# Optimization experiments

Measured on AMD Instinct MI355X. Metric: run time of the kernel, lower is better.

The kernel has to match this reference:

```python
"""Two-layer interleaved hybrid decoder trunk (Griffin RG-LRU / Mamba-2 SSD + SwiGLU + per-layer embeddings).

Layer i uses token mixer (i mod 2): 0 -> RG-LRU recurrent block (Hawk/Griffin), 1 -> Mamba-2 SSD mixer.
Each layer: h += mixer(rmsnorm(h)); h += swiglu(rmsnorm(h)); h += sigmoid(rmsnorm(h) W_g) * (p[i] W_p).
A final RMSNorm is applied.

Inputs:  x (BATCH, SEQ, D_MODEL) float32, p (DEPTH, BATCH, SEQ, 256) float32, plus weights.
Output:  (BATCH, SEQ, D_MODEL).
"""
import math
import jax, jax.numpy as jnp
from jax import lax

D_MODEL = 2048
BATCH = 4
SEQ = 2048
DEPTH = 2

N_MIXERS = 2
N_LAYERS_A = (DEPTH + 1) // 2
N_LAYERS_B = DEPTH // 2
NORM_EPS = 1e-6
PLE_DIM = 256
D_FF = -(-8 * D_MODEL // (3 * 256)) * 256
LRU_WIDTH = D_MODEL
LRU_HEADS = 8
LRU_BLOCK = LRU_WIDTH // LRU_HEADS
CONV_WIDTH = 4
LRU_C = 8.0
SSD_EXPAND = 2
SSD_INNER = SSD_EXPAND * D_MODEL
SSD_HEAD_DIM = 64
SSD_HEADS = SSD_INNER // SSD_HEAD_DIM
SSD_GROUPS = 8
SSD_HEADS_PER_GROUP = SSD_HEADS // SSD_GROUPS
SSD_STATE = 128
SSD_CHUNK = 128
SSD_CONV_DIM = SSD_INNER + 2 * SSD_GROUPS * SSD_STATE
SSD_IN_DIM = SSD_INNER + SSD_CONV_DIM + SSD_HEADS
SSD_NORM_GROUP = SSD_INNER // SSD_GROUPS


def rmsnorm(x, g):
    xf = x.astype(jnp.float32)
    y = xf * lax.rsqrt(jnp.mean(xf * xf, axis=-1, keepdims=True) + NORM_EPS)
    return (y * g.astype(jnp.float32)).astype(x.dtype)


def causal_dwconv(x, w, b):
    W = w.shape[0]
    S = x.shape[1]
    xp = jnp.pad(x, ((0, 0), (W - 1, 0), (0, 0)))
    y = b + xp[:, 0:S] * w[0]
    for k in range(1, W):
        y = y + xp[:, k:k + S] * w[k]
    return y


def _lin_combine(c1, c2):
    a1, b1 = c1
    a2, b2 = c2
    return (a1 * a2, a2 * b1 + b2)


def rglru_mixer(u, w_in, conv_w, conv_b, w_gate_r, b_gate_r, w_gate_i, b_gate_i, lam, w_out):
    bsz, S, _ = u.shape
    xy = u @ w_in
    xr, yg = jnp.split(xy, 2, axis=-1)
    yg = jax.nn.gelu(yg, approximate=True)
    xr = causal_dwconv(xr, conv_w, conv_b)
    xb = xr.reshape(bsz, S, LRU_HEADS, LRU_BLOCK)
    r = jax.nn.sigmoid(jnp.einsum('bshi,hij->bshj', xb, w_gate_r) + b_gate_r).reshape(bsz, S, LRU_WIDTH)
    i = jax.nn.sigmoid(jnp.einsum('bshi,hij->bshj', xb, w_gate_i) + b_gate_i).reshape(bsz, S, LRU_WIDTH)
    log_a = -LRU_C * r.astype(jnp.float32) * jax.nn.softplus(-lam.astype(jnp.float32))
    a = jnp.exp(log_a)
    mult = jnp.sqrt(-jnp.expm1(2.0 * log_a))
    bterm = mult * (i * xr).astype(jnp.float32)
    _, hs = lax.associative_scan(_lin_combine, (a, bterm), axis=1)
    y = hs.astype(u.dtype) * yg
    return y @ w_out


def segsum(x):
    T = x.shape[-1]
    cs = jnp.cumsum(x, axis=-1)
    diff = cs[..., :, None] - cs[..., None, :]
    mask = jnp.tril(jnp.ones((T, T), dtype=bool))
    return jnp.where(mask, diff, -jnp.inf)


def ssd_scan(x, dt, A, Bm, Cm):
    b, S, H, P = x.shape
    L = SSD_CHUNK
    nc = S // L
    G, E, N = SSD_GROUPS, SSD_HEADS_PER_GROUP, SSD_STATE
    X = (x * dt[..., None]).reshape(b, nc, L, G, E, P)
    Adt = (A * dt).reshape(b, nc, L, G, E).transpose(0, 3, 4, 1, 2)
    Bc = Bm.reshape(b, nc, L, G, N)
    Cc = Cm.reshape(b, nc, L, G, N)
    A_cs = jnp.cumsum(Adt, axis=-1)
    Lmat = jnp.exp(segsum(Adt))
    CB = jnp.einsum('bclgn,bcsgn->bgcls', Cc, Bc)
    scores = CB[:, :, None] * Lmat
    y_diag = jnp.einsum('bgecls,bcsgep->bclgep', scores, X)
    decay_states = jnp.exp(A_cs[..., -1:] - A_cs)
    states = jnp.einsum('bclgn,bgecl,bclgep->bcgepn', Bc, decay_states, X)
    states = jnp.concatenate([jnp.zeros_like(states[:, :1]), states], axis=1)
    chunk_tot = jnp.pad(A_cs[..., -1], ((0, 0), (0, 0), (0, 0), (1, 0)))
    decay_chunk = jnp.exp(segsum(chunk_tot))
    states_in = jnp.einsum('bgezc,bcgepn->bzgepn', decay_chunk, states)[:, :-1]
    y_off = jnp.einsum('bclgn,bcgepn,bgecl->bclgep', Cc, states_in, jnp.exp(A_cs))
    return (y_diag + y_off).reshape(b, S, H, P)


def ssd_mixer(u, w_in, conv_w, conv_b, dt_bias, a_log, d_skip, norm_g, w_out):
    b, S, _ = u.shape
    G, N = SSD_GROUPS, SSD_STATE
    zxbcdt = u @ w_in
    z = zxbcdt[..., :SSD_INNER]
    xbc = zxbcdt[..., SSD_INNER:SSD_INNER + SSD_CONV_DIM]
    dt = zxbcdt[..., SSD_INNER + SSD_CONV_DIM:]
    xbc = jax.nn.silu(causal_dwconv(xbc, conv_w, conv_b))
    xs = xbc[..., :SSD_INNER].reshape(b, S, SSD_HEADS, SSD_HEAD_DIM).astype(jnp.float32)
    Bm = xbc[..., SSD_INNER:SSD_INNER + G * N].reshape(b, S, G, N).astype(jnp.float32)
    Cm = xbc[..., SSD_INNER + G * N:].reshape(b, S, G, N).astype(jnp.float32)
    dt = jax.nn.softplus(dt.astype(jnp.float32) + dt_bias.astype(jnp.float32))
    A = -jnp.exp(a_log.astype(jnp.float32))
    y = ssd_scan(xs, dt, A, Bm, Cm)
    y = y + d_skip.astype(jnp.float32)[:, None] * xs
    y = y.reshape(b, S, SSD_INNER) * jax.nn.silu(z.astype(jnp.float32))
    yg = y.reshape(b, S, SSD_GROUPS, SSD_NORM_GROUP)
    yg = yg * lax.rsqrt(jnp.mean(yg * yg, axis=-1, keepdims=True) + NORM_EPS)
    y = (yg.reshape(b, S, SSD_INNER) * norm_g.astype(jnp.float32)).astype(u.dtype)
    return y @ w_out


def swiglu(u, w_gate, w_up, w_down):
    return (jax.nn.silu(u @ w_gate) * (u @ w_up)) @ w_down


def setup_inputs(seed: int = 0) -> dict:
    key = jax.random.key(seed)
    ks = jax.random.split(key, 32)
    f32 = jnp.float32
    nrm = lambda k, shape, scale: jax.random.normal(k, shape, f32) * scale
    gain = lambda k, shape: 1.0 + 0.02 * jax.random.normal(k, shape, f32)
    x = jax.random.normal(ks[0], (BATCH, SEQ, D_MODEL), f32)
    p = jax.random.normal(ks[1], (DEPTH, BATCH, SEQ, PLE_DIM), f32)
    norm_mix_g = gain(ks[2], (DEPTH, D_MODEL))
    norm_ffn_g = gain(ks[3], (DEPTH, D_MODEL))
    norm_ple_g = gain(ks[4], (DEPTH, D_MODEL))
    final_norm_g = gain(ks[5], (D_MODEL,))
    a_w_in = nrm(ks[6], (N_LAYERS_A, D_MODEL, 2 * LRU_WIDTH), D_MODEL ** -0.5)
    a_conv_w = nrm(ks[7], (N_LAYERS_A, CONV_WIDTH, LRU_WIDTH), CONV_WIDTH ** -0.5)
    a_conv_b = nrm(ks[8], (N_LAYERS_A, LRU_WIDTH), 0.01)
    a_w_gate_r = nrm(ks[9], (N_LAYERS_A, LRU_HEADS, LRU_BLOCK, LRU_BLOCK), LRU_BLOCK ** -0.5)
    a_b_gate_r = nrm(ks[10], (N_LAYERS_A, LRU_HEADS, LRU_BLOCK), 0.01)
    a_w_gate_i = nrm(ks[11], (N_LAYERS_A, LRU_HEADS, LRU_BLOCK, LRU_BLOCK), LRU_BLOCK ** -0.5)
    a_b_gate_i = nrm(ks[12], (N_LAYERS_A, LRU_HEADS, LRU_BLOCK), 0.01)
    u_a = jax.random.uniform(ks[13], (N_LAYERS_A, LRU_WIDTH), f32, 0.9, 0.999)
    s_a = u_a ** (1.0 / LRU_C)
    a_lambda = jnp.log(s_a) - jnp.log1p(-s_a)
    a_w_out = nrm(ks[14], (N_LAYERS_A, LRU_WIDTH, D_MODEL), LRU_WIDTH ** -0.5)
    b_w_in = nrm(ks[15], (N_LAYERS_B, D_MODEL, SSD_IN_DIM), D_MODEL ** -0.5)
    b_conv_w = nrm(ks[16], (N_LAYERS_B, CONV_WIDTH, SSD_CONV_DIM), CONV_WIDTH ** -0.5)
    b_conv_b = nrm(ks[17], (N_LAYERS_B, SSD_CONV_DIM), 0.01)
    dt0 = jnp.exp(jax.random.uniform(ks[18], (N_LAYERS_B, SSD_HEADS), f32, math.log(1e-3), math.log(1e-1)))
    b_dt_bias = dt0 + jnp.log(-jnp.expm1(-dt0))
    b_a_log = jnp.log(jax.random.uniform(ks[19], (N_LAYERS_B, SSD_HEADS), f32, 1.0, 16.0))
    b_d_skip = 1.0 + 0.1 * jax.random.normal(ks[20], (N_LAYERS_B, SSD_HEADS), f32)
    b_norm_g = gain(ks[21], (N_LAYERS_B, SSD_INNER))
    b_w_out = nrm(ks[22], (N_LAYERS_B, SSD_INNER, D_MODEL), SSD_INNER ** -0.5)
    ffn_w_gate = nrm(ks[23], (DEPTH, D_MODEL, D_FF), D_MODEL ** -0.5)
    ffn_w_up = nrm(ks[24], (DEPTH, D_MODEL, D_FF), D_MODEL ** -0.5)
    ffn_w_down = nrm(ks[25], (DEPTH, D_FF, D_MODEL), D_FF ** -0.5)
    ple_w_proj = nrm(ks[26], (DEPTH, PLE_DIM, D_MODEL), PLE_DIM ** -0.5)
    ple_w_gate = nrm(ks[27], (DEPTH, D_MODEL, D_MODEL), D_MODEL ** -0.5)
    return {"x": x, "p": p, "norm_mix_g": norm_mix_g, "norm_ffn_g": norm_ffn_g,
            "norm_ple_g": norm_ple_g, "final_norm_g": final_norm_g,
            "a_w_in": a_w_in, "a_conv_w": a_conv_w, "a_conv_b": a_conv_b,
            "a_w_gate_r": a_w_gate_r, "a_b_gate_r": a_b_gate_r,
            "a_w_gate_i": a_w_gate_i, "a_b_gate_i": a_b_gate_i,
            "a_lambda": a_lambda, "a_w_out": a_w_out,
            "b_w_in": b_w_in, "b_conv_w": b_conv_w, "b_conv_b": b_conv_b,
            "b_dt_bias": b_dt_bias, "b_a_log": b_a_log, "b_d_skip": b_d_skip,
            "b_norm_g": b_norm_g, "b_w_out": b_w_out,
            "ffn_w_gate": ffn_w_gate, "ffn_w_up": ffn_w_up, "ffn_w_down": ffn_w_down,
            "ple_w_proj": ple_w_proj, "ple_w_gate": ple_w_gate}


def reference(x, p, norm_mix_g, norm_ffn_g, norm_ple_g, final_norm_g,
              a_w_in, a_conv_w, a_conv_b, a_w_gate_r, a_b_gate_r, a_w_gate_i, a_b_gate_i,
              a_lambda, a_w_out,
              b_w_in, b_conv_w, b_conv_b, b_dt_bias, b_a_log, b_d_skip, b_norm_g, b_w_out,
              ffn_w_gate, ffn_w_up, ffn_w_down, ple_w_proj, ple_w_gate):
    h = x
    for i in range(DEPTH):
        u = rmsnorm(h, norm_mix_g[i])
        j = i // N_MIXERS
        if i % N_MIXERS == 0:
            m = rglru_mixer(u, a_w_in[j], a_conv_w[j], a_conv_b[j], a_w_gate_r[j], a_b_gate_r[j],
                            a_w_gate_i[j], a_b_gate_i[j], a_lambda[j], a_w_out[j])
        else:
            m = ssd_mixer(u, b_w_in[j], b_conv_w[j], b_conv_b[j], b_dt_bias[j], b_a_log[j],
                          b_d_skip[j], b_norm_g[j], b_w_out[j])
        h = h + m
        h = h + swiglu(rmsnorm(h, norm_ffn_g[i]), ffn_w_gate[i], ffn_w_up[i], ffn_w_down[i])
        gate = jax.nn.sigmoid(rmsnorm(h, norm_ple_g[i]) @ ple_w_gate[i])
        h = h + gate * (p[i].astype(h.dtype) @ ple_w_proj[i])
    return rmsnorm(h, final_norm_g)
```

## Files before the change

kernel.hip:

```cpp
#include <hip/hip_runtime.h>
#include <hip/hip_cooperative_groups.h>
#include <cstdio>
#include <cstdint>
namespace cg = cooperative_groups;

#ifndef ONE_LAUNCH
#define ONE_LAUNCH 1
#endif

#define LAS __attribute__((address_space(3)))
typedef unsigned short bf16_t;
typedef short bf16x8 __attribute__((ext_vector_type(8)));
typedef float f32x4 __attribute__((ext_vector_type(4)));
typedef float f32x2 __attribute__((ext_vector_type(2)));
typedef unsigned u32x4 __attribute__((ext_vector_type(4)));
typedef unsigned u32x2 __attribute__((ext_vector_type(2)));
typedef unsigned long long ss_t;
__device__ __forceinline__ void ss_add(ss_t* p, float v) { (void)__hip_atomic_fetch_add(p, (ss_t)(v * 1048576.0f), __ATOMIC_RELAXED, __HIP_MEMORY_SCOPE_AGENT); }
__device__ __forceinline__ float ss_rstd(const ss_t* p) { return rsqrtf((float)(*p) * (1.0f / (1048576.0f * 2048.0f)) + 1e-6f); }

constexpr int T = 8192, D = 2048, SEQ = 2048, DFF = 5632, PLE = 256;
constexpr int SSD_INNER = 4096, SSD_CONV = 6144, SSD_IN = 10304, SSD_IN_PAD = 10496, SSD_H = 64;
constexpr float EPS = 1e-6f;

// ... 312 lines not shown
                for (int bj = 0; bj < 2; ++bj)
#pragma unroll
                    for (int n = 0; n < 2; ++n) { const size_t o = off + bj * 128 + n * 16; const u32x2 hw = *(const u32x2*)(HBi + o); const u32x2 pw = *(const u32x2*)(PP + o);
                        const f32x4 a = acc[ai][bj][m][n]; f32x4 r;
                        r[0] = bflo(hw.x) + fsigmoid(rr * a[0]) * bflo(pw.x); r[1] = bfhi(hw.x) + fsigmoid(rr * a[1]) * bfhi(pw.x); r[2] = bflo(hw.y) + fsigmoid(rr * a[2]) * bflo(pw.y); r[3] = bfhi(hw.y) + fsigmoid(rr * a[3]) * bfhi(pw.y);
                        acc[ai][bj][m][n] = r; sq += (r[0] * r[0] + r[1] * r[1]) + (r[2] * r[2] + r[3] * r[3]); }
                sq += __shfl_xor(sq, 16); sq += __shfl_xor(sq, 32); if (fq == 0) ss_add(SSo + row, sq);
                asm volatile("" ::: "memory"); }
        asm volatile("s_waitcnt vmcnt(0)" ::: "memory");
        unsigned* pc = cnt + 64 * u.pm;
        if (fr == 0 && fq == 0) (void)__hip_atomic_fetch_add(pc, 1u, __ATOMIC_RELAXED, __HIP_MEMORY_SCOPE_AGENT);
        { unsigned spins = 0; while ((unsigned)__builtin_amdgcn_readfirstlane((int)__hip_atomic_load(pc, __ATOMIC_RELAXED, __HIP_MEMORY_SCOPE_AGENT)) < 64u) { __builtin_amdgcn_s_sleep(2); if (++spins > (1u << 20)) break; } }
        asm volatile("" ::: "memory");
#pragma unroll
        for (int ai = 0; ai < 2; ++ai)
#pragma unroll
            for (int m = 0; m < 4; ++m) { const int row = row0 + ai * 128 + m * 16; const size_t off = (size_t)row * D + col0;
                const ss_t tot = __hip_atomic_load(SSo + row, __ATOMIC_RELAXED, __HIP_MEMORY_SCOPE_AGENT); const float rs = rsqrtf((float)tot * (1.0f / (1048576.0f * 2048.0f)) + 1e-6f);
#pragma unroll
                for (int bj = 0; bj < 2; ++bj)
#pragma unroll
                    for (int n = 0; n < 2; ++n) { const int c = bj * 128 + n * 16; const f32x4 g4 = *(const f32x4*)(gfin + col0 + c); *(f32x4*)(out + off + c) = acc[ai][bj][m][n] * rs * g4; } }
    }
};
struct EpiSsdIn {
    static constexpr bool PERM = true;
    bf16_t* Z; bf16_t* XB; const ss_t* SS;
    __device__ __forceinline__ void operator()(const f32x4 (&acc)[2][2][4][2], const Unit& u, int wr, int wc, int fr, int fq) const {
        const int row0 = u.pm * 256 + wr * 64 + fr;
        const bool isz = u.pn < 16; bf16_t* base = isz ? Z : XB; const int ldc = isz ? SSD_INNER : SSD_CONV; const int col0 = (isz ? u.pn : u.pn - 16) * 256 + wc * 32 + 8 * fq;
#pragma unroll
        for (int ai = 0; ai < 2; ++ai)
#pragma unroll
            for (int m = 0; m < 4; ++m) { bf16_t* rowp = base + (size_t)(row0 + ai * 128 + m * 16) * ldc + col0; const float rr = ss_rstd(SS + row0 + ai * 128 + m * 16);
#pragma unroll
                for (int bj = 0; bj < 2; ++bj) { const f32x4 v0 = acc[ai][bj][m][0] * rr, v1 = acc[ai][bj][m][1] * rr;
                    u32x4 w; w.x = cvt_pk_bf16(v0[0], v0[1]); w.y = cvt_pk_bf16(v0[2], v0[3]); w.z = cvt_pk_bf16(v1[0], v1[1]); w.w = cvt_pk_bf16(v1[2], v1[3]);
                    *(u32x4*)(rowp + bj * 128) = w; } }
    }
};
struct EpiDtPart {
    static constexpr bool PERM = true;
    float* DTP;
    __device__ __forceinline__ void operator()(const f32x4 (&acc)[2][2][4][2], const Unit& u, int wr, int wc, int fr, int fq) const {
        const int row0 = u.pm * 256 + wr * 64 + fr;
        if (wc < 2) { const int col0 = wc * 32 + 8 * fq;
#pragma unroll
            for (int ai = 0; ai < 2; ++ai)
#pragma unroll
                for (int m = 0; m < 4; ++m) { float* rowp = DTP + (size_t)(row0 + ai * 128 + m * 16) * SSD_H + col0; *(f32x4*)rowp = acc[ai][0][m][0]; *(f32x4*)(rowp + 4) = acc[ai][0][m][1]; } }
    }
};

__device__ __forceinline__ void xpose_item(const float* src, int ld, bf16_t* dst, int K, int k0, LAS float* scr, int lane, const float* gk, bool nts) {
    if (src) {
#pragma unroll 8
        for (int i = 0; i < 32; ++i) { const int kk = 2 * i + (lane >> 5); scr[kk * 33 + (lane & 31)] = __builtin_nontemporal_load(src + (size_t)(k0 + kk) * ld + (lane & 31)); }
    } else {
#pragma unroll 8
        for (int i = 0; i < 32; ++i) { const int kk = 2 * i + (lane >> 5); scr[kk * 33 + (lane & 31)] = 0.f; }
    }
    const int c = lane & 7;
    f32x4 g0 = (f32x4){1.f, 1.f, 1.f, 1.f}, g1 = g0;
    if (gk) { g0 = *(const f32x4*)(gk + k0 + 8 * c); g1 = *(const f32x4*)(gk + k0 + 8 * c + 4); }
    asm volatile("s_waitcnt lgkmcnt(0)" ::: "memory");
#pragma unroll
    for (int j = 0; j < 4; ++j) { const int n = (lane >> 3) + 8 * j; const LAS float* s = scr + (8 * c) * 33 + n;
        u32x4 o; o.x = cvt_pk_bf16(s[0 * 33] * g0[0], s[1 * 33] * g0[1]); o.y = cvt_pk_bf16(s[2 * 33] * g0[2], s[3 * 33] * g0[3]); o.z = cvt_pk_bf16(s[4 * 33] * g1[0], s[5 * 33] * g1[1]); o.w = cvt_pk_bf16(s[6 * 33] * g1[2], s[7 * 33] * g1[3]);
        if (nts) __builtin_nontemporal_store(o, (u32x4*)(dst + (size_t)n * K + k0 + 8 * c)); else *(u32x4*)(dst + (size_t)n * K + k0 + 8 * c) = o; }
    asm volatile("s_waitcnt lgkmcnt(0)" ::: "memory");
}
__device__ __forceinline__ int xpose_all(const float* src, const float* src2, int ld, int K, int ndst, int nsrc, int mode, bf16_t* dst, int it, int NGW, LAS float* scr, int lane, const float* gvec = nullptr, bool nts = false) {
    const int nblk = ndst / 32, nitems = (K / 64) * nblk;
    for (; it < nitems; it += NGW) {
        const int kb = it / nblk, nb = it % nblk, n0 = nb * 32; const float* sp;
        if (mode == 0) sp = (n0 < nsrc) ? src + n0 : nullptr;
        else if (mode == 1) { const int unit = n0 >> 8, bj = (n0 >> 7) & 1, cl = n0 & 127; sp = (bj ? src2 : src) + unit * 128 + cl; }
        else if (mode == 3) { const int pn = n0 >> 8, cl = n0 & 255; sp = src + ((pn >> 2) & 1) * 2048 + ((pn & 3) + 4 * (pn >> 3)) * 256 + cl; }
        else { const int unit = n0 >> 8, bj = (n0 >> 7) & 1, cl = n0 & 127; sp = (bj ? src2 : src) + (size_t)(unit >> 1) * 65536 + (unit & 1) * 128 + cl; }
        xpose_item(sp, ld, dst + (size_t)n0 * K, K, kb * 64, scr, lane, gvec, nts);
    }
    return it - nitems;
}
__device__ __forceinline__ void rms_row(const float* xrow, const float* g, bf16_t* orow, int lane) {
    const f32x4* xr = (const f32x4*)xrow + lane; f32x4 v[8]; float s = 0.f;
#pragma unroll
    for (int j = 0; j < 8; ++j) { v[j] = xr[64 * j]; s += (v[j][0] * v[j][0] + v[j][1] * v[j][1]) + (v[j][2] * v[j][2] + v[j][3] * v[j][3]); }
    const float rstd = rsqrtf(wave_sum(s) * (1.f / D) + EPS);
    const f32x4* gr = (const f32x4*)g + lane;
#pragma unroll
    for (int j = 0; j < 8; ++j) { const f32x4 gv = gr[64 * j]; const f32x4 o = v[j] * rstd * gv; u32x2 w; w.x = cvt_pk_bf16(o[0], o[1]); w.y = cvt_pk_bf16(o[2], o[3]); ((u32x2*)orow)[lane + 64 * j] = w; }
}
__device__ __forceinline__ void rms_phase(const float* X, const float* g, bf16_t* O, int gw, int NGW, int lane) {
    for (int m = gw; m < T; m += NGW) rms_row(X + (size_t)m * D, g, O + (size_t)m * D, lane);
}
__device__ __forceinline__ void final_norm_phase(const bf16_t* HB, const float* g, float* out, int gw, int NGW, int lane) {
    for (int m = gw; m < T; m += NGW) {
        const u32x4* hr = (const u32x4*)(HB + (size_t)m * D) + lane; float f[4][8]; float s = 0.f;
#pragma unroll
        for (int j = 0; j < 4; ++j) { const u32x4 v = hr[64 * j]; f[j][0] = bflo(v.x); f[j][1] = bfhi(v.x); f[j][2] = bflo(v.y); f[j][3] = bfhi(v.y); f[j][4] = bflo(v.z); f[j][5] = bfhi(v.z); f[j][6] = bflo(v.w); f[j][7] = bfhi(v.w);
#pragma unroll
            for (int e = 0; e < 8; ++e) s += f[j][e] * f[j][e]; }
        const float rstd = rsqrtf(wave_sum(s) * (1.f / D) + EPS);
        float* orow = out + (size_t)m * D;
#pragma unroll
        for (int j = 0; j < 4; ++j) { const int c0 = 8 * lane + 512 * j; const f32x4 g0 = *(const f32x4*)(g + c0), g1 = *(const f32x4*)(g + c0 + 4);
            *(f32x4*)(orow + c0) = (f32x4){f[j][0] * rstd * g0[0], f[j][1] * rstd * g0[1], f[j][2] * rstd * g0[2], f[j][3] * rstd * g0[3]};
            *(f32x4*)(orow + c0 + 4) = (f32x4){f[j][4] * rstd * g1[0], f[j][5] * rstd * g1[1], f[j][6] * rstd * g1[2], f[j][7] * rstd * g1[3]}; }
    }
}
template <bool SILU>
__device__ __forceinline__ void conv_phase(const bf16_t* src, const float* w, const float* b, bf16_t* dst, int C, int gt, int NGT) {
    const int c8n = C / 8; const int nitems = (T / 16) * c8n;
    for (int it = gt; it < nitems; it += NGT) {
        const int rb = it / c8n, c0 = (it % c8n) * 8, row0 = rb * 16;
        float wt[4][8], bs[8];
#pragma unroll
        for (int k = 0; k < 4; ++k) { const f32x4 w0 = *(const f32x4*)(w + (size_t)k * C + c0), w1 = *(const f32x4*)(w + (size_t)k * C + c0 + 4);
            wt[k][0] = w0[0]; wt[k][1] = w0[1]; wt[k][2] = w0[2]; wt[k][3] = w0[3]; wt[k][4] = w1[0]; wt[k][5] = w1[1]; wt[k][6] = w1[2]; wt[k][7] = w1[3]; }
        { const f32x4 b0 = *(const f32x4*)(b + c0), b1 = *(const f32x4*)(b + c0 + 4); bs[0] = b0[0]; bs[1] = b0[1]; bs[2] = b0[2]; bs[3] = b0[3]; bs[4] = b1[0]; bs[5] = b1[1]; bs[6] = b1[2]; bs[7] = b1[3]; }
        const bool head = (row0 & (SEQ - 1)) == 0;
        const bf16_t* sp = src + (size_t)row0 * C + c0;
        u32x4 x0, x1, x2;
        if (head) { x0 = (u32x4){0u, 0u, 0u, 0u}; x1 = x0; x2 = x0; }
        else { x0 = *(const u32x4*)(sp - (size_t)3 * C); x1 = *(const u32x4*)(sp - (size_t)2 * C); x2 = *(const u32x4*)(sp - (size_t)C); }
#pragma unroll 4
        for (int r = 0; r < 16; ++r) {
            const u32x4 x3 = *(const u32x4*)(sp + (size_t)r * C);
            const unsigned xa[4][4] = {{x0.x, x0.y, x0.z, x0.w}, {x1.x, x1.y, x1.z, x1.w}, {x2.x, x2.y, x2.z, x2.w}, {x3.x, x3.y, x3.z, x3.w}};
            float a[8];
#pragma unroll
            for (int j = 0; j < 8; ++j) a[j] = bs[j];
#pragma unroll
            for (int k = 0; k < 4; ++k)
#pragma unroll
                for (int q = 0; q < 4; ++q) { a[2 * q] += wt[k][2 * q] * bflo(xa[k][q]); a[2 * q + 1] += wt[k][2 * q + 1] * bfhi(xa[k][q]); }
            if (SILU) {
#pragma unroll
                for (int j = 0; j < 8; ++j) a[j] = fsilu(a[j]); }
            u32x4 o; o.x = cvt_pk_bf16(a[0], a[1]); o.y = cvt_pk_bf16(a[2], a[3]); o.z = cvt_pk_bf16(a[4], a[5]); o.w = cvt_pk_bf16(a[6], a[7]);
            *(u32x4*)(dst + (size_t)(row0 + r) * C + c0) = o;
            x0 = x1; x1 = x2; x2 = x3;
        }
    }
}
__device__ __forceinline__ void lru_scan_phase(const bf16_t* DD, const bf16_t* BB, const bf16_t* YG, bf16_t* Y, LAS float* sm, int tid, int bid, int G) {
    const int cq = tid & 7, sub = tid >> 3;
    LAS f32x4* sP = (LAS f32x4*)sm; LAS f32x4* sH = sP + 512;
    for (int w = bid; w < 256; w += G) {
        const int b = w >> 6, ch = (w & 63) * 32 + cq * 4; const size_t base = ((size_t)b * SEQ + (size_t)sub * 32) * D + ch;
        f32x4 P = (f32x4){1.f, 1.f, 1.f, 1.f}, Hh = (f32x4){0.f, 0.f, 0.f, 0.f};
#pragma unroll 8
        for (int t = 0; t < 32; ++t) { const u32x2 dw = *(const u32x2*)(DD + base + (size_t)t * D), bw = *(const u32x2*)(BB + base + (size_t)t * D);
            const f32x4 a = (f32x4){1.f - bflo(dw.x), 1.f - bfhi(dw.x), 1.f - bflo(dw.y), 1.f - bfhi(dw.y)}, bv = (f32x4){bflo(bw.x), bfhi(bw.x), bflo(bw.y), bfhi(bw.y)}; Hh = a * Hh + bv; P = P * a; }
        sP[tid] = P; sH[tid] = Hh;
        __syncthreads();
        f32x4 h = (f32x4){0.f, 0.f, 0.f, 0.f};
        for (int k = 0; k < sub; ++k) h = sP[k * 8 + cq] * h + sH[k * 8 + cq];
#pragma unroll 8
        for (int t = 0; t < 32; ++t) { const u32x2 dw = *(const u32x2*)(DD + base + (size_t)t * D), bw = *(const u32x2*)(BB + base + (size_t)t * D); const u32x2 yg = *(const u32x2*)(YG + base + (size_t)t * D);
            const f32x4 a = (f32x4){1.f - bflo(dw.x), 1.f - bfhi(dw.x), 1.f - bflo(dw.y), 1.f - bfhi(dw.y)}, bv = (f32x4){bflo(bw.x), bfhi(bw.x), bflo(bw.y), bfhi(bw.y)};
            h = a * h + bv; u32x2 o; o.x = cvt_pk_bf16(h[0] * bflo(yg.x), h[1] * bfhi(yg.x)); o.y = cvt_pk_bf16(h[2] * bflo(yg.y), h[3] * bfhi(yg.y)); *(u32x2*)(Y + base + (size_t)t * D) = o; }
        __syncthreads();
    }
}
constexpr int SS_RS = 136;
constexpr int SS_CT = 0, SS_BT = 34816, SS_XT = 69632, SS_XW = 87040, SS_SIN = 104448, SS_CS = 121856, SS_DTV = 122368;
__device__ __forceinline__ void ssd_phase(const bf16_t* XBC, const float* DT  , const ss_t* SSq, const float* dtb, const bf16_t* Z, const float* a_log, const float* d_skip, bf16_t* YS, LAS unsigned char* lds, int tid, int wid, int lane, int bid, int G) {
    const int fr = lane & 15, fq = lane >> 4;
    LAS bf16_t* Ct = (LAS bf16_t*)(lds + SS_CT); LAS bf16_t* Bt = (LAS bf16_t*)(lds + SS_BT); LAS bf16_t* XT = (LAS bf16_t*)(lds + SS_XT); LAS bf16_t* XW = (LAS bf16_t*)(lds + SS_XW);
    LAS bf16_t* Sin = (LAS bf16_t*)(lds + SS_SIN); LAS float* csv = (LAS float*)(lds + SS_CS); LAS float* dtv = (LAS float*)(lds + SS_DTV);
    for (int w = bid; w < 256; w += G) {
        const int b = w >> 6, h = w & 63, g = h >> 3;
        const float A = -expf(a_log[h]), Dh = d_skip[h], dtbh = dtb[h];
        f32x4 Sacc[4];
#pragma unroll
        for (int pt = 0; pt < 4; ++pt) Sacc[pt] = (f32x4){0.f, 0.f, 0.f, 0.f};
        u32x4 cr[4], br[4], xr2[2]; float d0 = 0.f, d1 = 0.f;
        const unsigned voffC = (unsigned)(((tid >> 4) * SSD_CONV + 5120 + g * 128 + (tid & 15) * 8) * 2), voffX = (unsigned)(((tid & 127) * SSD_CONV + h * 64 + (tid >> 7) * 8) * 2);
#define SSD_GLOADS(cc) do { const size_t r0_ = (size_t)b * SEQ + (size_t)(cc) * 128; const char* xr_ = (const char*)(XBC + r0_ * SSD_CONV); \
            _Pragma("unroll") for (int k = 0; k < 4; ++k) { const char* kb_ = xr_ + (size_t)k * (32 * SSD_CONV * 2); \
                cr[k] = *(const u32x4*)(kb_ + voffC); br[k] = *(const u32x4*)(kb_ + voffC - 2048); } \
            _Pragma("unroll") for (int k = 0; k < 2; ++k) xr2[k] = *(const u32x4*)(xr_ + voffX + k * 64); \
            if (wid == 0) { const size_t i0_ = (r0_ + 2 * lane) * SSD_H + h; float s0_ = 0.f, s1_ = 0.f; \
                _Pragma("unroll") for (int q = 0; q < 8; ++q) { s0_ += DT[(size_t)q * T * SSD_H + i0_]; s1_ += DT[(size_t)q * T * SSD_H + i0_ + SSD_H]; } \
                d0 = fsoftplus(ss_rstd(SSq + r0_ + 2 * lane) * s0_ + dtbh); d1 = fsoftplus(ss_rstd(SSq + r0_ + 2 * lane + 1) * s1_ + dtbh); } } while (0)
        SSD_GLOADS(0);
        for (int c = 0; c < 16; ++c) {
            const size_t row0 = (size_t)b * SEQ + (size_t)c * 128;
            __syncthreads();
            if (wid == 0) {
                const int l0 = 2 * lane;
                const float a0 = A * d0, a1 = A * d1; float incl = a0 + a1;
#pragma unroll
                for (int o = 1; o < 64; o <<= 1) { const float tv = __shfl_up(incl, o); if (lane >= o) incl += tv; }
                csv[l0 + 1] = incl; csv[l0] = incl - a1; dtv[l0] = d0; dtv[l0 + 1] = d1;
            }
#pragma unroll
            for (int pt = 0; pt < 4; ++pt) { u32x2 wv; wv.x = cvt_pk_bf16(Sacc[pt][0], Sacc[pt][1]); wv.y = cvt_pk_bf16(Sacc[pt][2], Sacc[pt][3]);
                *(LAS u32x2*)(Sin + (16 * pt + fr) * SS_RS + 16 * wid + 4 * fq) = wv; }
#pragma unroll
            for (int k = 0; k < 4; ++k) { const int it = tid + 512 * k, r = it >> 4, c16 = it & 15;
                *(LAS u32x4*)(Ct + r * SS_RS + c16 * 8) = cr[k]; *(LAS u32x4*)(Bt + r * SS_RS + c16 * 8) = br[k]; }
            __syncthreads();
            const float total = csv[127];
#pragma unroll
            for (int k = 0; k < 2; ++k) { const int it = tid + 512 * k, sx = it & 127, oct = it >> 7; const float dts = dtv[sx], dtw = dts * __expf(total - csv[sx]);
                const unsigned xw[4] = {xr2[k].x, xr2[k].y, xr2[k].z, xr2[k].w};
#pragma unroll
                for (int j = 0; j < 4; ++j) { const float x0 = bflo(xw[j]), x1 = bfhi(xw[j]);
                    const unsigned pa = cvt_pk_bf16(x0 * dts, x1 * dts), pb = cvt_pk_bf16(x0 * dtw, x1 * dtw);
                    XT[(oct * 8 + 2 * j) * SS_RS + sx] = (bf16_t)(pa & 0xffffu); XT[(oct * 8 + 2 * j + 1) * SS_RS + sx] = (bf16_t)(pa >> 16);
                    XW[(oct * 8 + 2 * j) * SS_RS + sx] = (bf16_t)(pb & 0xffffu); XW[(oct * 8 + 2 * j + 1) * SS_RS + sx] = (bf16_t)(pb >> 16); } }
            __syncthreads();
            if (c + 1 < 16) SSD_GLOADS(c + 1);
            const int lrow = 16 * wid + fr; const float csl = csv[lrow];

            bf16x8 Cfr[4];
#pragma unroll
            for (int ks = 0; ks < 4; ++ks) Cfr[ks] = *(const LAS bf16x8*)(Ct + lrow * SS_RS + 32 * ks + 8 * fq);
            unsigned gp[8][2];
#pragma unroll
            for (int t = 0; t < 8; ++t) {
                if (t <= wid) {
                    f32x4 acc = (f32x4){0.f, 0.f, 0.f, 0.f};
#pragma unroll
                    for (int ks = 0; ks < 4; ++ks) { const bf16x8 bfr = *(const LAS bf16x8*)(Bt + (16 * t + fr) * SS_RS + 32 * ks + 8 * fq); acc = __builtin_amdgcn_mfma_f32_16x16x32_bf16(bfr, Cfr[ks], acc, 0, 0, 0); }
                    const f32x4 cs4 = *(const LAS f32x4*)(csv + 16 * t + 4 * fq); float v[4];
#pragma unroll
                    for (int r = 0; r < 4; ++r) { const int sx = 16 * t + 4 * fq + r; v[r] = (sx <= lrow) ? acc[r] * __expf(csl - cs4[r]) : 0.f; }
                    gp[t][0] = cvt_pk_bf16(v[0], v[1]); gp[t][1] = cvt_pk_bf16(v[2], v[3]);
                } else { gp[t][0] = 0u; gp[t][1] = 0u; }
                __builtin_amdgcn_sched_barrier(0);
            }
            f32x4 accd[4], acco[4];
#pragma unroll
            for (int pt = 0; pt < 4; ++pt) { accd[pt] = (f32x4){0.f, 0.f, 0.f, 0.f}; acco[pt] = (f32x4){0.f, 0.f, 0.f, 0.f}; }
#pragma unroll
            for (int u = 0; u < 4; ++u) {
                if (2 * u <= wid) {
                    u32x4 gq; gq.x = gp[2 * u][0]; gq.y = gp[2 * u][1]; gq.z = gp[2 * u + 1][0]; gq.w = gp[2 * u + 1][1];
                    const bf16x8 gfr = __builtin_bit_cast(bf16x8, gq);
#pragma unroll
                    for (int pt = 0; pt < 4; ++pt) { const u32x2 lo = *(const LAS u32x2*)(XT + (16 * pt + fr) * SS_RS + 32 * u + 4 * fq), hi = *(const LAS u32x2*)(XT + (16 * pt + fr) * SS_RS + 32 * u + 16 + 4 * fq);
                        u32x4 xq; xq.x = lo.x; xq.y = lo.y; xq.z = hi.x; xq.w = hi.y;
                        accd[pt] = __builtin_amdgcn_mfma_f32_16x16x32_bf16(__builtin_bit_cast(bf16x8, xq), gfr, accd[pt], 0, 0, 0); }
                }
                __builtin_amdgcn_sched_barrier(0);
            }
#pragma unroll
            for (int ks = 0; ks < 4; ++ks) {
#pragma unroll
                for (int pt = 0; pt < 4; ++pt) { const bf16x8 sfr = *(const LAS bf16x8*)(Sin + (16 * pt + fr) * SS_RS + 32 * ks + 8 * fq); acco[pt] = __builtin_amdgcn_mfma_f32_16x16x32_bf16(sfr, Cfr[ks], acco[pt], 0, 0, 0); }
                __builtin_amdgcn_sched_barrier(0); }
            {
                const float el = __expf(csl); const size_t grow = row0 + lrow;
#pragma unroll
                for (int pt = 0; pt < 4; ++pt) { const int pc = h * 64 + 16 * pt + 4 * fq;
                    const u32x2 xv = *(const u32x2*)(XBC + grow * SSD_CONV + pc), zv = *(const u32x2*)(Z + grow * SSD_INNER + pc);
                    const float xs[4] = {bflo(xv.x), bfhi(xv.x), bflo(xv.y), bfhi(xv.y)}, zs[4] = {bflo(zv.x), bfhi(zv.x), bflo(zv.y), bfhi(zv.y)}; float y[4];
#pragma unroll
                    for (int r = 0; r < 4; ++r) y[r] = (accd[pt][r] + el * acco[pt][r] + Dh * xs[r]) * fsilu(zs[r]);
                    u32x2 o; o.x = cvt_pk_bf16(y[0], y[1]); o.y = cvt_pk_bf16(y[2], y[3]); *(u32x2*)(YS + grow * SSD_INNER + pc) = o; }
            }
            {
                const float eT = __expf(total);
#pragma unroll
                for (int pt = 0; pt < 4; ++pt) Sacc[pt] = Sacc[pt] * eT;
#pragma unroll
                for (int u = 0; u < 4; ++u) { unsigned short bs[8];
#pragma unroll
                    for (int e = 0; e < 8; ++e) bs[e] = Bt[(32 * u + 8 * fq + e) * SS_RS + 16 * wid + fr];
                    u32x4 bq; bq.x = (unsigned)bs[0] | ((unsigned)bs[1] << 16); bq.y = (unsigned)bs[2] | ((unsigned)bs[3] << 16); bq.z = (unsigned)bs[4] | ((unsigned)bs[5] << 16); bq.w = (unsigned)bs[6] | ((unsigned)bs[7] << 16);
                    const bf16x8 pfr = __builtin_bit_cast(bf16x8, bq);
#pragma unroll
                    for (int pt = 0; pt < 4; ++pt) { const bf16x8 qfr = *(const LAS bf16x8*)(XW + (16 * pt + fr) * SS_RS + 32 * u + 8 * fq); Sacc[pt] = __builtin_amdgcn_mfma_f32_16x16x32_bf16(pfr, qfr, Sacc[pt], 0, 0, 0); }
                    __builtin_amdgcn_sched_barrier(0); }
            }
        }
        __syncthreads();
    }
#undef SSD_GLOADS
}
__device__ __forceinline__ void gnorm_phase(bf16_t* YS, const float* ng, int gw, int NGW, int lane) {
    for (int row = gw; row < T; row += NGW) {
        bf16_t* p = YS + (size_t)row * SSD_INNER + lane * 8; u32x4 v[8]; float sq[8];
#pragma unroll
        for (int g = 0; g < 8; ++g) v[g] = *(const u32x4*)(p + g * 512);
#pragma unroll
        for (int g = 0; g < 8; ++g) { const float f0 = bflo(v[g].x), f1 = bfhi(v[g].x), f2 = bflo(v[g].y), f3 = bfhi(v[g].y), f4 = bflo(v[g].z), f5 = bfhi(v[g].z), f6 = bflo(v[g].w), f7 = bfhi(v[g].w);
            sq[g] = ((f0 * f0 + f1 * f1) + (f2 * f2 + f3 * f3)) + ((f4 * f4 + f5 * f5) + (f6 * f6 + f7 * f7)); }
#pragma unroll
        for (int o = 1; o < 64; o <<= 1)
#pragma unroll
            for (int g = 0; g < 8; ++g) sq[g] += __shfl_xor(sq[g], o);
#pragma unroll
        for (int g = 0; g < 8; ++g) { const float rstd = rsqrtf(sq[g] * (1.f / 512.f) + EPS);
            const f32x4 g0 = *(const f32x4*)(ng + g * 512 + lane * 8), g1 = *(const f32x4*)(ng + g * 512 + lane * 8 + 4);
            u32x4 o; o.x = cvt_pk_bf16(bflo(v[g].x) * rstd * g0[0], bfhi(v[g].x) * rstd * g0[1]); o.y = cvt_pk_bf16(bflo(v[g].y) * rstd * g0[2], bfhi(v[g].y) * rstd * g0[3]);
            o.z = cvt_pk_bf16(bflo(v[g].z) * rstd * g1[0], bfhi(v[g].z) * rstd * g1[1]); o.w = cvt_pk_bf16(bflo(v[g].w) * rstd * g1[2], bfhi(v[g].w) * rstd * g1[3]);
            *(u32x4*)(p + g * 512) = o; }
    }
}

#define XB_TMO      128
#define XB_XCNT(j)  (256  + 64 * (j))
#define XB_XSUB(j)  (1280 + 64 * (j))
#define XB_XGEN(j)  (2304 + 64 * (j))
#define XB_TOP      3328
#define XB_TOPGEN   3392
#define XCD_BAR_WORDS 3456
#define XB_SPIN_CAP (1u << 18)
__device__ __forceinline__ unsigned xb_ld(unsigned* p)              { return __hip_atomic_load(p, __ATOMIC_RELAXED, __HIP_MEMORY_SCOPE_AGENT); }
__device__ __forceinline__ unsigned xb_add(unsigned* p, unsigned v) { return __hip_atomic_fetch_add(p, v, __ATOMIC_RELAXED, __HIP_MEMORY_SCOPE_AGENT); }
__device__ __forceinline__ unsigned xb_xcc_id() { return (unsigned)__builtin_amdgcn_s_getreg((3 << 11) | 20) & 0xFu; }
#define XB_SPIN(cond, bar) do { unsigned _sp = 0; while (cond) { __builtin_amdgcn_s_sleep(1); \
    if ((++_sp & 255u) == 0u) { if (xb_ld(&(bar)[XB_TMO])) break; if (_sp > XB_SPIN_CAP) { atomicAdd(&(bar)[XB_TMO], 1u); break; } } } } while (0)
struct XcdBarrier { unsigned* bar; unsigned x; volatile LAS unsigned* st; };
__device__ __forceinline__ XcdBarrier xcd_barrier_post(unsigned* bar, volatile LAS unsigned* st) {
    XcdBarrier b; b.bar = bar; b.x = xb_xcc_id(); b.st = st;
    if (threadIdx.x == 0) (void)xb_add(&bar[XB_XCNT(b.x)], 1u);
    return b;
}
__device__ __forceinline__ void xcd_barrier_complete(unsigned* bar, unsigned x, unsigned& nloc, unsigned& nx) {
    const unsigned G = gridDim.x * gridDim.y * gridDim.z;
    unsigned sum, cnt, mine, sp = 0u;
    for (;;) {
        sum = 0u; cnt = 0u; mine = 0u;
#pragma unroll
        for (unsigned j = 0; j < 16; ++j) { const unsigned c = xb_ld(&bar[XB_XCNT(j)]); sum += c; cnt += (c > 0u) ? 1u : 0u; mine = (j == x) ? c : mine; }
        if (sum == G) break;
        __builtin_amdgcn_s_sleep(1);
        if ((++sp & 255u) == 0u) { if (xb_ld(&bar[XB_TMO])) break; if (sp > XB_SPIN_CAP) { atomicAdd(&bar[XB_TMO], 1u); break; } }
    }
    nloc = mine > 0u ? mine : 1u; nx = cnt > 0u ? cnt : 1u;
// ... 28 lines not shown
}

constexpr int NPH = 25;
#ifndef PHMASK
#define PHMASK 0x1ffffff
#endif
#define PH_ON(k) (((PHMASK) >> (k)) & 1)
#ifndef DUPMASK
#define DUPMASK 0
#endif
#ifndef DUPN
#define DUPN 1
#endif
struct Args { const float* in[28]; float* out; unsigned char* ws; int ph_lo, ph_hi; };

__global__ void __launch_bounds__(512) mega(Args a_byval) {
    extern __shared__ __attribute__((aligned(16))) unsigned char lds_raw[];
    cg::grid_group grid = cg::this_grid();
    const int ph_lo = a_byval.ph_lo, ph_hi = a_byval.ph_hi;
    volatile LAS unsigned* misc = (volatile LAS unsigned*)((LAS unsigned char*)lds_raw + 135168);
    if (threadIdx.x < 2) misc[threadIdx.x] = 0u;
    __syncthreads();
    (void)xcd_barrier_post((unsigned*)(a_byval.ws + WS_BAR), misc);
    for (int ph = ph_lo; ph < ph_hi; ++ph) {
        if ((0x641640u >> ph) & 1u) continue;
        const int reps = (ph == 0) ? 2 : (((DUPMASK >> ph) & 1) ? 1 + DUPN : 1);
        for (int rep = 0; rep < reps; ++rep) {
        const __attribute__((address_space(4))) Args* ap = (const __attribute__((address_space(4))) Args*)__builtin_amdgcn_kernarg_segment_ptr();
        asm volatile("" : "+s"(ap));
        int tid = threadIdx.x; asm volatile("" : "+v"(tid));
#define a (*ap)
        LAS unsigned char* lds = (LAS unsigned char*)lds_raw;
        const int lane = tid & 63, wid = __builtin_amdgcn_readfirstlane(tid >> 6);
        int bid_ = blockIdx.x, G_ = gridDim.x; asm volatile("" : "+s"(bid_), "+s"(G_));
        const int bid = bid_, G = G_, gw = bid * 8 + wid, NGW = G * 8, gt = bid * 512 + tid, NGT = G * 512;
        unsigned char* ws = a.ws;
        const float *x = a.in[0], *p = a.in[1], *norm_mix_g = a.in[2], *norm_ffn_g = a.in[3], *norm_ple_g = a.in[4], *final_g = a.in[5];
        bf16_t* U = (bf16_t*)(ws + WS_U); bf16_t* PB = (bf16_t*)(ws + WS_PB); bf16_t* PP = (bf16_t*)(ws + WS_PP);
        const int layer = (ph >= 12 && ph < 24) ? 1 : 0;

        LAS float* scr = (LAS float*)(lds + wid * 8448);
        const int phx = (ph == 0 && rep == 1) ? 12 : ph;
        switch (phx) {
        case 0: case 12: if (!PH_ON(0)) break; {
            const int lyr = (phx == 12) ? 1 : 0;
            int it = gw;
            if (lyr == 0) {
                it = xpose_all(a.in[6], nullptr, 4096, 2048, 4096, 4096, 3, (bf16_t*)(ws + WS_W_IN), it, NGW, scr, lane);
                it = xpose_all(a.in[9], a.in[11], 256, 256, 4096, 4096, 2, (bf16_t*)(ws + WS_W_GATE), it, NGW, scr, lane);
                it = xpose_all(a.in[14], nullptr, 2048, 2048, 2048, 2048, 0, (bf16_t*)(ws + WS_W_AOUT), it, NGW, scr, lane);
                for (int i = gt; i < 2 * T * PLE / 8; i += NGT) { const f32x4 v0 = ((const f32x4*)p)[2 * i], v1 = ((const f32x4*)p)[2 * i + 1];
                    u32x4 o; o.x = cvt_pk_bf16(v0[0], v0[1]); o.y = cvt_pk_bf16(v0[2], v0[3]); o.z = cvt_pk_bf16(v1[0], v1[1]); o.w = cvt_pk_bf16(v1[2], v1[3]); ((u32x4*)PB)[i] = o; }
            } else {
                it = xpose_all(a.in[15], nullptr, SSD_IN, 2048, SSD_IN, SSD_IN, 0, (bf16_t*)(ws + WS_WB_IN), it, NGW, scr, lane, norm_mix_g + D, true);
                it = xpose_all(a.in[22], nullptr, 2048, 4096, 2048, 2048, 0, (bf16_t*)(ws + WS_WB_OUT), it, NGW, scr, lane, nullptr, true);
            }
            it = xpose_all(a.in[23] + (size_t)lyr * D * DFF, a.in[24] + (size_t)lyr * D * DFF, DFF, 2048, 2 * DFF, 2 * DFF, 1, (bf16_t*)(ws + (lyr ? WS_W_GU : WS_W_GU0)), it, NGW, scr, lane, norm_ffn_g + lyr * D, lyr != 0);
            it = xpose_all(a.in[25] + (size_t)lyr * D * DFF, nullptr, 2048, DFF, 2048, 2048, 0, (bf16_t*)(ws + (lyr ? WS_W_D : WS_W_D0)), it, NGW, scr, lane, nullptr, lyr != 0);
            it = xpose_all(a.in[27] + (size_t)lyr * D * D, nullptr, 2048, 2048, 2048, 2048, 0, (bf16_t*)(ws + (lyr ? WS_W_PG1 : WS_W_PG)), it, NGW, scr, lane, norm_ple_g + lyr * D, lyr != 0);
            it = xpose_all(a.in[26] + (size_t)lyr * PLE * D, nullptr, 2048, 256, 2048, 2048, 0, (bf16_t*)(ws + (lyr ? WS_W_PP1 : WS_W_PP)), it, NGW, scr, lane, nullptr, lyr != 0);
            if (lyr == 0) { rms_phase(x, norm_mix_g, U, gw, NGW, lane);
                for (int i = gt; i < 6 * T + 1024; i += NGT) ((ss_t*)(ws + WS_SS))[i] = 0ull;   }
        } break;
        case 1: if (!PH_ON(1)) break; {
            pg8::Gemm g{U, (const bf16_t*)(ws + WS_W_IN), T, 4096, 2048, 2048, 2048, 0}; pg8::StaticOrder S; S.init(T, 4096, G, bid);
            EpiXY E{(bf16_t*)(ws + WS_XRPRE), (bf16_t*)(ws + WS_YG)}; pg8::gemm_phase(lds, g, S, E, tid);
        } break;
        case 2: if (!PH_ON(2)) break; if (gt < D) ((float*)(ws + WS_SPT))[gt] = -8.0f * log1pf(expf(-a.in[13][gt]));
            conv_phase<false>((const bf16_t*)(ws + WS_XRPRE), a.in[7], a.in[8], (bf16_t*)(ws + WS_XRC), D, gt, NGT); break;
        case 3: if (!PH_ON(3)) break; {
            pg8::Gemm g{(const bf16_t*)(ws + WS_XRC), (const bf16_t*)(ws + WS_W_GATE), T, 4096, 256, 2048, 256, 2}; pg8::StaticOrder S; S.init(T, 4096, G, bid);
            EpiGates E{(const bf16_t*)(ws + WS_XRC), a.in[10], a.in[12], (const float*)(ws + WS_SPT), (bf16_t*)(ws + WS_AA), (bf16_t*)(ws + WS_BB)}; pg8::gemm_phase(lds, g, S, E, tid);
        } break;
        case 4: if (!PH_ON(4)) break; lru_scan_phase((const bf16_t*)(ws + WS_AA), (const bf16_t*)(ws + WS_BB), (const bf16_t*)(ws + WS_YG), (bf16_t*)(ws + WS_Y), (LAS float*)lds, tid, bid, G); break;
        case 5: if (!PH_ON(5)) break; {
            pg8::Gemm g{(const bf16_t*)(ws + WS_Y), (const bf16_t*)(ws + WS_W_AOUT), T, 2048, 2048, 2048, 2048, 0}; pg8::StaticOrder S; S.init(T, 2048, G, bid);
            EpiResid<true> E{x, U, (ss_t*)(ws + WS_SS)}; pg8::gemm_phase(lds, g, S, E, tid);
        } break;
        case 7: case 19: if (!PH_ON(7)) break; {
            pg8::Gemm g{U, (const bf16_t*)(ws + (layer ? WS_W_GU : WS_W_GU0)), T, 2 * DFF, 2048, 2048, 2048, 0}; pg8::StaticOrder S; S.init(T, 2 * DFF, G, bid);
            EpiSwiGLU E{(bf16_t*)(ws + WS_ACT), (const ss_t*)(ws + WS_SS) + (layer ? 3 : 0) * T}; pg8::gemm_phase(lds, g, S, E, tid);
        } break;
        case 8: case 20: if (!PH_ON(8)) break; {
            pg8::Gemm g{(const bf16_t*)(ws + WS_ACT), (const bf16_t*)(ws + (layer ? WS_W_D : WS_W_D0)), T, 2048, DFF, DFF, DFF, 0}; pg8::StaticOrder S; S.init(T, 2048, G, bid);
            EpiResid<false> E{U, U, (ss_t*)(ws + WS_SS) + (layer ? 4 : 1) * T}; pg8::gemm_phase(lds, g, S, E, tid);
        } break;
        case 11: case 23: if (!PH_ON(11)) break; {
            pg8::StaticOrder S; S.init(T, 2048, G, bid);
            { pg8::Gemm g{PB + (size_t)layer * T * PLE, (const bf16_t*)(ws + (layer ? WS_W_PP1 : WS_W_PP)), T, 2048, 256, 256, 256, 0}; EpiPP4 E{PP}; pg8::gemm_phase(lds, g, S, E, tid); }
            pg8::Gemm g{U, (const bf16_t*)(ws + (layer ? WS_W_PG1 : WS_W_PG)), T, 2048, 2048, 2048, 2048, 0};
            if (layer == 0) { EpiPle<true> E{U, PP, (const ss_t*)(ws + WS_SS) + 1 * T, (bf16_t*)(ws + WS_U2), (ss_t*)(ws + WS_SS) + 2 * T}; pg8::gemm_phase(lds, g, S, E, tid); }
            else if (G == 256) { EpiPleFinal E{U, PP, (const ss_t*)(ws + WS_SS) + 4 * T, (ss_t*)(ws + WS_SS) + 5 * T, (unsigned*)(ws + WS_CNT), final_g, a.out}; pg8::gemm_phase(lds, g, S, E, tid); }
            else { EpiPle<false> E{U, PP, (const ss_t*)(ws + WS_SS) + 4 * T, (bf16_t*)(ws + WS_U2), nullptr}; pg8::gemm_phase(lds, g, S, E, tid); }
        } break;
        case 13: if (!PH_ON(13)) break; {
            pg8::Gemm g{(const bf16_t*)(ws + WS_U2), (const bf16_t*)(ws + WS_WB_IN), T, 10240, 2048, 2048, 2048, 0}; pg8::StaticOrder S; S.init(T, 10240, G, bid);
            EpiSsdIn E{(bf16_t*)(ws + WS_Z), (bf16_t*)(ws + WS_XBCPRE), (const ss_t*)(ws + WS_SS) + 2 * T}; pg8::gemm_phase(lds, g, S, E, tid);
            if (bid < 256) {
                const int ks = bid >> 5;
                pg8::Gemm g2{(const bf16_t*)(ws + WS_U2) + ks * 256, (const bf16_t*)(ws + WS_WB_IN) + (size_t)10240 * 2048 + ks * 256, T, 256, 256, 2048, 2048, 0}; pg8::StaticOrder S2; S2.init(T, 256, 32, bid & 31);
                EpiDtPart E2{(float*)(ws + WS_DTP) + (size_t)ks * T * SSD_H}; pg8::gemm_phase(lds, g2, S2, E2, tid); }
        } break;
        case 14: if (!PH_ON(14)) break; conv_phase<true>((const bf16_t*)(ws + WS_XBCPRE), a.in[16], a.in[17], (bf16_t*)(ws + WS_XBC), SSD_CONV, gt, NGT); break;
        case 15: if (!PH_ON(15)) break; ssd_phase((const bf16_t*)(ws + WS_XBC), (const float*)(ws + WS_DTP), (const ss_t*)(ws + WS_SS) + 2 * T, a.in[18], (const bf16_t*)(ws + WS_Z), a.in[19], a.in[20], (bf16_t*)(ws + WS_YS), lds, tid, wid, lane, bid, G); break;
        case 16: if (!PH_ON(16)) break; gnorm_phase((bf16_t*)(ws + WS_YS), a.in[21], gw, NGW, lane); break;
        case 17: if (!PH_ON(17)) break; {
            pg8::Gemm g{(const bf16_t*)(ws + WS_YS), (const bf16_t*)(ws + WS_WB_OUT), T, 2048, 4096, 4096, 4096, 0}; pg8::StaticOrder S; S.init(T, 2048, G, bid);
            EpiResid<false> E{(const bf16_t*)(ws + WS_U2), U, (ss_t*)(ws + WS_SS) + 3 * T}; pg8::gemm_phase(lds, g, S, E, tid);
        } break;
        case 24: if (!PH_ON(24)) break; if (G != 256) final_norm_phase((const bf16_t*)(ws + WS_U2), final_g, a.out, gw, NGW, lane); break;
        default: break;
        }
        if (rep + 1 < reps) continue;
// ... 34 lines not shown
```

Before: 2.264 ms.

## Double-buffer SSD cumsum scan and prefetch dt two chunks ahead; drop nontemporal stores

The SSD chunk loop now keeps the per-chunk dt cumsum in two alternating LDS buffers. Wave 0 computes the scan for the next chunk and loads dt for the chunk after it while the current chunk's matmuls run, which removes one __syncthreads per chunk. The weight-transpose path also drops its nontemporal-store option and always uses ordinary stores. The first change shortens the serial dependency at each chunk start, at the cost of wave 0 doing extra work during compute and holding dt values one more iteration.

Result: no change. 2.242 ms (-1.0%).

```diff
diff --git a/kernel.hip b/kernel.hip
--- a/kernel.hip
+++ b/kernel.hip
@@ -388,7 +388,7 @@
     }
 };
 
-__device__ __forceinline__ void xpose_item(const float* src, int ld, bf16_t* dst, int K, int k0, LAS float* scr, int lane, const float* gk, bool nts) {
+__device__ __forceinline__ void xpose_item(const float* src, int ld, bf16_t* dst, int K, int k0, LAS float* scr, int lane, const float* gk) {
     if (src) {
 #pragma unroll 8
         for (int i = 0; i < 32; ++i) { const int kk = 2 * i + (lane >> 5); scr[kk * 33 + (lane & 31)] = __builtin_nontemporal_load(src + (size_t)(k0 + kk) * ld + (lane & 31)); }
@@ -403,10 +403,10 @@
 #pragma unroll
     for (int j = 0; j < 4; ++j) { const int n = (lane >> 3) + 8 * j; const LAS float* s = scr + (8 * c) * 33 + n;
         u32x4 o; o.x = cvt_pk_bf16(s[0 * 33] * g0[0], s[1 * 33] * g0[1]); o.y = cvt_pk_bf16(s[2 * 33] * g0[2], s[3 * 33] * g0[3]); o.z = cvt_pk_bf16(s[4 * 33] * g1[0], s[5 * 33] * g1[1]); o.w = cvt_pk_bf16(s[6 * 33] * g1[2], s[7 * 33] * g1[3]);
-        if (nts) __builtin_nontemporal_store(o, (u32x4*)(dst + (size_t)n * K + k0 + 8 * c)); else *(u32x4*)(dst + (size_t)n * K + k0 + 8 * c) = o; }
+        *(u32x4*)(dst + (size_t)n * K + k0 + 8 * c) = o; }
     asm volatile("s_waitcnt lgkmcnt(0)" ::: "memory");
 }
-__device__ __forceinline__ int xpose_all(const float* src, const float* src2, int ld, int K, int ndst, int nsrc, int mode, bf16_t* dst, int it, int NGW, LAS float* scr, int lane, const float* gvec = nullptr, bool nts = false) {
+__device__ __forceinline__ int xpose_all(const float* src, const float* src2, int ld, int K, int ndst, int nsrc, int mode, bf16_t* dst, int it, int NGW, LAS float* scr, int lane, const float* gvec = nullptr) {
     const int nblk = ndst / 32, nitems = (K / 64) * nblk;
     for (; it < nitems; it += NGW) {
         const int kb = it / nblk, nb = it % nblk, n0 = nb * 32; const float* sp;
@@ -414,7 +414,7 @@
         else if (mode == 1) { const int unit = n0 >> 8, bj = (n0 >> 7) & 1, cl = n0 & 127; sp = (bj ? src2 : src) + unit * 128 + cl; }
         else if (mode == 3) { const int pn = n0 >> 8, cl = n0 & 255; sp = src + ((pn >> 2) & 1) * 2048 + ((pn & 3) + 4 * (pn >> 3)) * 256 + cl; }
         else { const int unit = n0 >> 8, bj = (n0 >> 7) & 1, cl = n0 & 127; sp = (bj ? src2 : src) + (size_t)(unit >> 1) * 65536 + (unit & 1) * 128 + cl; }
-        xpose_item(sp, ld, dst + (size_t)n0 * K, K, kb * 64, scr, lane, gvec, nts);
+        xpose_item(sp, ld, dst + (size_t)n0 * K, K, kb * 64, scr, lane, gvec);
     }
     return it - nitems;
 }
@@ -505,7 +505,7 @@
 __device__ __forceinline__ void ssd_phase(const bf16_t* XBC, const float* DT  , const ss_t* SSq, const float* dtb, const bf16_t* Z, const float* a_log, const float* d_skip, bf16_t* YS, LAS unsigned char* lds, int tid, int wid, int lane, int bid, int G) {
     const int fr = lane & 15, fq = lane >> 4;
     LAS bf16_t* Ct = (LAS bf16_t*)(lds + SS_CT); LAS bf16_t* Bt = (LAS bf16_t*)(lds + SS_BT); LAS bf16_t* XT = (LAS bf16_t*)(lds + SS_XT); LAS bf16_t* XW = (LAS bf16_t*)(lds + SS_XW);
-    LAS bf16_t* Sin = (LAS bf16_t*)(lds + SS_SIN); LAS float* csv = (LAS float*)(lds + SS_CS); LAS float* dtv = (LAS float*)(lds + SS_DTV);
+    LAS bf16_t* Sin = (LAS bf16_t*)(lds + SS_SIN); LAS float* csbuf = (LAS float*)(lds + SS_CS);
     for (int w = bid; w < 256; w += G) {
         const int b = w >> 6, h = w & 63, g = h >> 3;
         const float A = -expf(a_log[h]), Dh = d_skip[h], dtbh = dtb[h];
@@ -518,27 +518,25 @@
             _Pragma("unroll") for (int k = 0; k < 4; ++k) { const char* kb_ = xr_ + (size_t)k * (32 * SSD_CONV * 2); \
                 cr[k] = *(const u32x4*)(kb_ + voffC); br[k] = *(const u32x4*)(kb_ + voffC - 2048); } \
             _Pragma("unroll") for (int k = 0; k < 2; ++k) xr2[k] = *(const u32x4*)(xr_ + voffX + k * 64); \
-            if (wid == 0) { const size_t i0_ = (r0_ + 2 * lane) * SSD_H + h; float s0_ = 0.f, s1_ = 0.f; \
-                _Pragma("unroll") for (int q = 0; q < 8; ++q) { s0_ += DT[(size_t)q * T * SSD_H + i0_]; s1_ += DT[(size_t)q * T * SSD_H + i0_ + SSD_H]; } \
-                d0 = fsoftplus(ss_rstd(SSq + r0_ + 2 * lane) * s0_ + dtbh); d1 = fsoftplus(ss_rstd(SSq + r0_ + 2 * lane + 1) * s1_ + dtbh); } } while (0)
+            } while (0)
+#define SSD_DTLOAD(cc) do { const size_t r0_ = (size_t)b * SEQ + (size_t)(cc) * 128; const size_t i0_ = (r0_ + 2 * lane) * SSD_H + h; float s0_ = 0.f, s1_ = 0.f; \
+            _Pragma("unroll") for (int q = 0; q < 8; ++q) { s0_ += DT[(size_t)q * T * SSD_H + i0_]; s1_ += DT[(size_t)q * T * SSD_H + i0_ + SSD_H]; } \
+            d0 = fsoftplus(ss_rstd(SSq + r0_ + 2 * lane) * s0_ + dtbh); d1 = fsoftplus(ss_rstd(SSq + r0_ + 2 * lane + 1) * s1_ + dtbh); } while (0)
+#define SSD_SCAN(buf) do { const int l0 = 2 * lane; const float a0 = A * d0, a1 = A * d1; float incl = a0 + a1; \
+            _Pragma("unroll") for (int o = 1; o < 64; o <<= 1) { const float tv = __shfl_up(incl, o); if (lane >= o) incl += tv; } \
+            (buf)[l0 + 1] = incl; (buf)[l0] = incl - a1; (buf)[128 + l0] = d0; (buf)[128 + l0 + 1] = d1; } while (0)
         SSD_GLOADS(0);
+        if (wid == 0) { SSD_DTLOAD(0); SSD_SCAN(csbuf); SSD_DTLOAD(1); }
         for (int c = 0; c < 16; ++c) {
             const size_t row0 = (size_t)b * SEQ + (size_t)c * 128;
             __syncthreads();
-            if (wid == 0) {
-                const int l0 = 2 * lane;
-                const float a0 = A * d0, a1 = A * d1; float incl = a0 + a1;
-#pragma unroll
-                for (int o = 1; o < 64; o <<= 1) { const float tv = __shfl_up(incl, o); if (lane >= o) incl += tv; }
-                csv[l0 + 1] = incl; csv[l0] = incl - a1; dtv[l0] = d0; dtv[l0 + 1] = d1;
-            }
+            LAS float* csv = csbuf + (c & 1) * 256; LAS float* dtv = csv + 128;
 #pragma unroll
             for (int pt = 0; pt < 4; ++pt) { u32x2 wv; wv.x = cvt_pk_bf16(Sacc[pt][0], Sacc[pt][1]); wv.y = cvt_pk_bf16(Sacc[pt][2], Sacc[pt][3]);
                 *(LAS u32x2*)(Sin + (16 * pt + fr) * SS_RS + 16 * wid + 4 * fq) = wv; }
 #pragma unroll
             for (int k = 0; k < 4; ++k) { const int it = tid + 512 * k, r = it >> 4, c16 = it & 15;
                 *(LAS u32x4*)(Ct + r * SS_RS + c16 * 8) = cr[k]; *(LAS u32x4*)(Bt + r * SS_RS + c16 * 8) = br[k]; }
-            __syncthreads();
             const float total = csv[127];
 #pragma unroll
             for (int k = 0; k < 2; ++k) { const int it = tid + 512 * k, sx = it & 127, oct = it >> 7; const float dts = dtv[sx], dtw = dts * __expf(total - csv[sx]);
@@ -550,6 +548,7 @@
                     XW[(oct * 8 + 2 * j) * SS_RS + sx] = (bf16_t)(pb & 0xffffu); XW[(oct * 8 + 2 * j + 1) * SS_RS + sx] = (bf16_t)(pb >> 16); } }
             __syncthreads();
             if (c + 1 < 16) SSD_GLOADS(c + 1);
+            if (wid == 0 && c + 1 < 16) { LAS float* nb = csbuf + ((c + 1) & 1) * 256; SSD_SCAN(nb); if (c + 2 < 16) SSD_DTLOAD(c + 2); }
             const int lrow = 16 * wid + fr; const float csl = csv[lrow];
 
             bf16x8 Cfr[4];
@@ -617,6 +616,8 @@
         __syncthreads();
     }
 #undef SSD_GLOADS
+#undef SSD_DTLOAD
+#undef SSD_SCAN
 }
 __device__ __forceinline__ void gnorm_phase(bf16_t* YS, const float* ng, int gw, int NGW, int lane) {
     for (int row = gw; row < T; row += NGW) {
@@ -751,13 +752,13 @@
                 for (int i = gt; i < 2 * T * PLE / 8; i += NGT) { const f32x4 v0 = ((const f32x4*)p)[2 * i], v1 = ((const f32x4*)p)[2 * i + 1];
                     u32x4 o; o.x = cvt_pk_bf16(v0[0], v0[1]); o.y = cvt_pk_bf16(v0[2], v0[3]); o.z = cvt_pk_bf16(v1[0], v1[1]); o.w = cvt_pk_bf16(v1[2], v1[3]); ((u32x4*)PB)[i] = o; }
             } else {
-                it = xpose_all(a.in[15], nullptr, SSD_IN, 2048, SSD_IN, SSD_IN, 0, (bf16_t*)(ws + WS_WB_IN), it, NGW, scr, lane, norm_mix_g + D, true);
-                it = xpose_all(a.in[22], nullptr, 2048, 4096, 2048, 2048, 0, (bf16_t*)(ws + WS_WB_OUT), it, NGW, scr, lane, nullptr, true);
+                it = xpose_all(a.in[15], nullptr, SSD_IN, 2048, SSD_IN, SSD_IN, 0, (bf16_t*)(ws + WS_WB_IN), it, NGW, scr, lane, norm_mix_g + D);
+                it = xpose_all(a.in[22], nullptr, 2048, 4096, 2048, 2048, 0, (bf16_t*)(ws + WS_WB_OUT), it, NGW, scr, lane);
             }
-            it = xpose_all(a.in[23] + (size_t)lyr * D * DFF, a.in[24] + (size_t)lyr * D * DFF, DFF, 2048, 2 * DFF, 2 * DFF, 1, (bf16_t*)(ws + (lyr ? WS_W_GU : WS_W_GU0)), it, NGW, scr, lane, norm_ffn_g + lyr * D, lyr != 0);
-            it = xpose_all(a.in[25] + (size_t)lyr * D * DFF, nullptr, 2048, DFF, 2048, 2048, 0, (bf16_t*)(ws + (lyr ? WS_W_D : WS_W_D0)), it, NGW, scr, lane, nullptr, lyr != 0);
-            it = xpose_all(a.in[27] + (size_t)lyr * D * D, nullptr, 2048, 2048, 2048, 2048, 0, (bf16_t*)(ws + (lyr ? WS_W_PG1 : WS_W_PG)), it, NGW, scr, lane, norm_ple_g + lyr * D, lyr != 0);
-            it = xpose_all(a.in[26] + (size_t)lyr * PLE * D, nullptr, 2048, 256, 2048, 2048, 0, (bf16_t*)(ws + (lyr ? WS_W_PP1 : WS_W_PP)), it, NGW, scr, lane, nullptr, lyr != 0);
+            it = xpose_all(a.in[23] + (size_t)lyr * D * DFF, a.in[24] + (size_t)lyr * D * DFF, DFF, 2048, 2 * DFF, 2 * DFF, 1, (bf16_t*)(ws + (lyr ? WS_W_GU : WS_W_GU0)), it, NGW, scr, lane, norm_ffn_g + lyr * D);
+            it = xpose_all(a.in[25] + (size_t)lyr * D * DFF, nullptr, 2048, DFF, 2048, 2048, 0, (bf16_t*)(ws + (lyr ? WS_W_D : WS_W_D0)), it, NGW, scr, lane);
+            it = xpose_all(a.in[27] + (size_t)lyr * D * D, nullptr, 2048, 2048, 2048, 2048, 0, (bf16_t*)(ws + (lyr ? WS_W_PG1 : WS_W_PG)), it, NGW, scr, lane, norm_ple_g + lyr * D);
+            it = xpose_all(a.in[26] + (size_t)lyr * PLE * D, nullptr, 2048, 256, 2048, 2048, 0, (bf16_t*)(ws + (lyr ? WS_W_PP1 : WS_W_PP)), it, NGW, scr, lane);
             if (lyr == 0) { rms_phase(x, norm_mix_g, U, gw, NGW, lane);
                 for (int i = gt; i < 6 * T + 1024; i += NGT) ((ss_t*)(ws + WS_SS))[i] = 0ull;   }
         } break;
```
